# Optimization experiments

Hardware: AMD Instinct MI355X
Metric: run time of the kernel (lower is better)

## Reference

```python
import jax, jax.numpy as jnp
from jax import lax

D_MODEL = 1024
BATCH = 4
SEQ = 8192
DEPTH = 4
DEC_BATCH = 8
DEC_SEQ = 64
PAST_LEN = 2048

CHUNK = 64
N_MIXERS = 2
N_ATTN = (DEPTH + 1) // 2
N_HGRN = DEPTH // 2
N_HEADS = 16
N_KV = 4
HEAD_DIM = 64
GROUP = N_HEADS // N_KV
ROT_DIM = HEAD_DIM // 4
ROPE_THETA = 500000.0
WINDOW = 128
WIN_CHUNKS = WINDOW // CHUNK
Q_DIM = N_HEADS * HEAD_DIM
KV_DIM = N_KV * HEAD_DIM
HG_EXPAND = 128
HG_HEADS = D_MODEL // HG_EXPAND
HG_DK = HG_EXPAND
HG_DV = D_MODEL // HG_HEADS
HG_F = HG_HEADS * HG_DK
D_FF = 4 * D_MODEL
EPS = 1e-5


def rmsnorm(x, g):
    xf = x.astype(jnp.float32)
    y = xf * lax.rsqrt(jnp.mean(xf * xf, axis=-1, keepdims=True) + EPS)
    return (y * g.astype(jnp.float32)).astype(x.dtype)


def rope_partial(x, pos):
    half = ROT_DIM // 2
    inv_freq = ROPE_THETA ** (-(jnp.arange(half, dtype=jnp.float32) * 2.0) / ROT_DIM)
    ang = pos[:, None] * inv_freq[None, :]
    cos = jnp.cos(ang)[None, :, None, :]
    sin = jnp.sin(ang)[None, :, None, :]
    xf = x.astype(jnp.float32)
    x1, x2, rest = xf[..., :half], xf[..., half:ROT_DIM], xf[..., ROT_DIM:]
    out = jnp.concatenate([x1 * cos - x2 * sin, x2 * cos + x1 * sin, rest], axis=-1)
    return out.astype(x.dtype)


def attn_project(h, w_qkv, pos):
    B, T, _ = h.shape
    qkv = h @ w_qkv
    q, k, v = jnp.split(qkv, [Q_DIM, Q_DIM + KV_DIM], axis=-1)
    q = rope_partial(q.reshape(B, T, N_HEADS, HEAD_DIM), pos)
    k = rope_partial(k.reshape(B, T, N_KV, HEAD_DIM), pos)
    v = v.reshape(B, T, N_KV, HEAD_DIM)
    return q, k, v


def banded_sink_attention(q, k, v, valid, sinks):
    B, N, Q = q.shape[:3]
    qg = q.reshape(B, N, Q, N_KV, GROUP, HEAD_DIM)
    s = jnp.einsum('bnqkgd,bnskd->bnkgqs', qg, k,
                   preferred_element_type=jnp.float32) * (HEAD_DIM ** -0.5)
    s = jnp.where(valid[None, :, None, None, None, :], s, -jnp.inf)
    sink = sinks.astype(jnp.float32).reshape(N_KV, GROUP)[None, None, :, :, None, None]
    m = jnp.maximum(jnp.max(s, axis=-1, keepdims=True), sink)
    e = jnp.exp(s - m)
    p = e / (jnp.sum(e, axis=-1, keepdims=True) + jnp.exp(sink - m))
    o = jnp.einsum('bnkgqs,bnskd->bnqkgd', p.astype(v.dtype), v)
    return o.reshape(B, N, Q, N_HEADS, HEAD_DIM)


def swa_prompt(h, w_qkv, w_o, sinks):
    B, T, _ = h.shape
    pos = jnp.arange(T, dtype=jnp.float32)
    q, k, v = attn_project(h, w_qkv, pos)
    nc = T // CHUNK
    qc = q.reshape(B, nc, CHUNK, N_HEADS, HEAD_DIM)
    pad = ((0, 0), (WIN_CHUNKS, 0), (0, 0), (0, 0), (0, 0))
    kp = jnp.pad(k.reshape(B, nc, CHUNK, N_KV, HEAD_DIM), pad)
    vp = jnp.pad(v.reshape(B, nc, CHUNK, N_KV, HEAD_DIM), pad)
    kb = jnp.concatenate([kp[:, w:w + nc] for w in range(WIN_CHUNKS + 1)], axis=2)
    vb = jnp.concatenate([vp[:, w:w + nc] for w in range(WIN_CHUNKS + 1)], axis=2)
    key_chunk = jnp.repeat(jnp.arange(WIN_CHUNKS + 1), CHUNK)
    valid = (jnp.arange(nc)[:, None] + key_chunk[None, :] - WIN_CHUNKS) >= 0
    o = banded_sink_attention(qc, kb, vb, valid, sinks)
    out = o.reshape(B, T, Q_DIM) @ w_o
    return out, k[:, T - WINDOW:], v[:, T - WINDOW:]


def swa_sample(h, cache_k, cache_v, w_qkv, w_o, sinks):
    B, T, _ = h.shape
    pos = PAST_LEN + jnp.arange(T, dtype=jnp.float32)
    q, k, v = attn_project(h, w_qkv, pos)
    keys = jnp.concatenate([cache_k.astype(k.dtype), k], axis=1)
    vals = jnp.concatenate([cache_v.astype(v.dtype), v], axis=1)
    valid = jnp.ones((1, keys.shape[1]), dtype=bool)
    o = banded_sink_attention(q[:, None], keys[:, None], vals[:, None], valid, sinks)
    out = o.reshape(B, T, Q_DIM) @ w_o
    W = cache_k.shape[1]
    return out, keys[:, T:].astype(cache_k.dtype), vals[:, T:].astype(cache_v.dtype)


def hgrn_scan(q, k, v, logf, s0):
    B, T, H, DK = q.shape
    DV = v.shape[-1]
    L = CHUNK if T % CHUNK == 0 else T
    n = T // L

    def to_blocks(a):
        return a.reshape(B, n, L, H, a.shape[-1]).transpose(1, 0, 3, 2, 4)

    causal = jnp.tril(jnp.ones((L, L), dtype=bool))[:, :, None]

    def step(S, blk):
        qb, kb, vb, gb = blk
        b = jnp.cumsum(gb, axis=2)
        diff = b[:, :, :, None, :] - b[:, :, None, :, :]
        decay = jnp.where(causal, jnp.exp(jnp.where(causal, diff, 0.0)), 0.0)
        scores = jnp.einsum('bhtk,bhsk,bhtsk->bhts', qb, kb, decay)
        o = (jnp.einsum('bhts,bhsv->bhtv', scores, vb)
             + jnp.einsum('bhtk,bhkv->bhtv', qb * jnp.exp(b), S))
        b_last = b[:, :, -1:, :]
        S_new = (jnp.exp(b_last[:, :, 0, :])[..., None] * S
                 + jnp.einsum('bhsk,bhsv->bhkv', kb * jnp.exp(b_last - b), vb))
        return S_new, o

    S_fin, o = lax.scan(step, s0, (to_blocks(q), to_blocks(k), to_blocks(v), to_blocks(logf)))
    o = o.transpose(1, 0, 3, 2, 4).reshape(B, T, H, DV)
    return o, S_fin


def hgrn2_mix(h, s0, w_in, lb, out_norm, w_o):
    B, T, _ = h.shape
    z = h @ w_in
    zq, zf, zi, zg = jnp.split(z, [HG_F, 2 * HG_F, 2 * HG_F + D_MODEL], axis=-1)
    q = jax.nn.silu(zq.astype(jnp.float32)).reshape(B, T, HG_HEADS, HG_DK)
    zf = zf.astype(jnp.float32).reshape(B, T, HG_HEADS, HG_DK)
    lbh = lb.reshape(HG_HEADS, HG_DK)
    logf = jnp.log(lbh + (1.0 - lbh) * jax.nn.sigmoid(zf))
    k = (1.0 - lbh) * jax.nn.sigmoid(-zf)
    v = zi.astype(jnp.float32).reshape(B, T, HG_HEADS, HG_DV)
    o, S = hgrn_scan(q, k, v, logf, s0)
    o = rmsnorm(o, out_norm) * jax.nn.silu(zg.astype(jnp.float32).reshape(B, T, HG_HEADS, HG_DV))
    out = o.reshape(B, T, D_MODEL).astype(h.dtype) @ w_o
    return out, S


def sqrelu_mlp(h, w_up, w_down):
    return jnp.square(jax.nn.relu(h @ w_up)) @ w_down


def setup_inputs(seed: int = 0) -> dict:
    key = jax.random.key(seed)
    ks = jax.random.split(key, 20)
    f32 = jnp.float32

    def nrm(k, shape, scale):
        return jax.random.normal(k, shape, f32) * scale

    cache_rows = min(WINDOW, PAST_LEN)
    return {
        "x_prompt": nrm(ks[0], (BATCH, SEQ, D_MODEL), 1.0),
        "x_sample": nrm(ks[1], (DEC_BATCH, DEC_SEQ, D_MODEL), 1.0),
        "cache_k": nrm(ks[2], (N_ATTN, DEC_BATCH, cache_rows, N_KV, HEAD_DIM), 1.0),
        "cache_v": nrm(ks[3], (N_ATTN, DEC_BATCH, cache_rows, N_KV, HEAD_DIM), 1.0),
        "state_s": nrm(ks[4], (N_HGRN, DEC_BATCH, HG_HEADS, HG_DK, HG_DV), 0.5),
        "mixer_norm": 1.0 + nrm(ks[5], (DEPTH, D_MODEL), 0.01),
        "mlp_norm": 1.0 + nrm(ks[6], (DEPTH, D_MODEL), 0.01),
        "attn_w_qkv": nrm(ks[7], (N_ATTN, D_MODEL, Q_DIM + 2 * KV_DIM), D_MODEL ** -0.5),
        "attn_w_o": nrm(ks[8], (N_ATTN, Q_DIM, D_MODEL), Q_DIM ** -0.5),
        "attn_sinks": nrm(ks[9], (N_ATTN, N_HEADS), 0.5),
        "hgrn_w_in": nrm(ks[10], (N_HGRN, D_MODEL, 2 * HG_F + 2 * D_MODEL), D_MODEL ** -0.5),
        "hgrn_lb": nrm(ks[11], (N_HGRN, HG_F), 1.0),
        "hgrn_out_norm": 1.0 + nrm(ks[12], (N_HGRN, HG_DV), 0.01),
        "hgrn_w_o": nrm(ks[13], (N_HGRN, D_MODEL, D_MODEL), D_MODEL ** -0.5),
        "mlp_w_up": nrm(ks[14], (DEPTH, D_MODEL, D_FF), D_MODEL ** -0.5),
        "mlp_w_down": nrm(ks[15], (DEPTH, D_FF, D_MODEL), D_FF ** -0.5),
        "final_norm": 1.0 + nrm(ks[16], (D_MODEL,), 0.01),
    }


def reference(x_prompt, x_sample, cache_k, cache_v, state_s, mixer_norm, mlp_norm,
              attn_w_qkv, attn_w_o, attn_sinks, hgrn_w_in, hgrn_lb, hgrn_out_norm,
              hgrn_w_o, mlp_w_up, mlp_w_down, final_norm):
    yp, ys = x_prompt, x_sample
    lb_all = jnp.cumsum(jax.nn.softmax(hgrn_lb.astype(jnp.float32), axis=0), axis=0)
    lb_all = lb_all - lb_all[0:1]
    kp_l, vp_l, sp_l, ks_l, vs_l, ss_l = [], [], [], [], [], []
    for i in range(DEPTH):
        j = i // N_MIXERS
        hp = rmsnorm(yp, mixer_norm[i])
        hs = rmsnorm(ys, mixer_norm[i])
        if i % N_MIXERS == 0:
            op, kp, vp = swa_prompt(hp, attn_w_qkv[j], attn_w_o[j], attn_sinks[j])
            os_, kn, vn = swa_sample(hs, cache_k[j], cache_v[j], attn_w_qkv[j], attn_w_o[j], attn_sinks[j])
            kp_l.append(kp.astype(cache_k.dtype))
            vp_l.append(vp.astype(cache_v.dtype))
            ks_l.append(kn)
            vs_l.append(vn)
        else:
            s0 = jnp.zeros((yp.shape[0], HG_HEADS, HG_DK, HG_DV), jnp.float32)
            op, sp = hgrn2_mix(hp, s0, hgrn_w_in[j], lb_all[j], hgrn_out_norm[j], hgrn_w_o[j])
            os_, sn = hgrn2_mix(hs, state_s[j].astype(jnp.float32), hgrn_w_in[j], lb_all[j],
                                hgrn_out_norm[j], hgrn_w_o[j])
            sp_l.append(sp.astype(state_s.dtype))
            ss_l.append(sn.astype(state_s.dtype))
        yp = yp + op
        ys = ys + os_
        yp = yp + sqrelu_mlp(rmsnorm(yp, mlp_norm[i]), mlp_w_up[i], mlp_w_down[i])
        ys = ys + sqrelu_mlp(rmsnorm(ys, mlp_norm[i]), mlp_w_up[i], mlp_w_down[i])
    yp = rmsnorm(yp, final_norm)
    ys = rmsnorm(ys, final_norm)
    return (yp, ys, jnp.stack(kp_l), jnp.stack(vp_l), jnp.stack(sp_l),
            jnp.stack(ks_l), jnp.stack(vs_l), jnp.stack(ss_l))
```

## Files before the change

### kernel.hip

```cpp
#include <hip/hip_runtime.h>
#include <hip/hip_cooperative_groups.h>
#include <cstdio>
#include <cstdint>
namespace cg = cooperative_groups;
namespace pg8 {
#define PG8_LAS __attribute__((address_space(3)))
typedef unsigned short bf16_t;
typedef short bf16x8 __attribute__((ext_vector_type(8)));
typedef float f32x4 __attribute__((ext_vector_type(4)));
typedef unsigned u32x4 __attribute__((ext_vector_type(4)));
constexpr int BM = 256, BK = 64, HALF = 128, HTB = HALF * BK * 2  , STAGE_BYTES = 8 * HTB, NXCD = 8, WGM = 8;

__host__ __device__ __forceinline__ int lds_byte(int r, int c) { const int st = (r >> 4) * 2 + (c >> 5), rr = r & 15, cc = c & 31, ob = rr * 64 + cc * 2; return st * 1024 + (ob ^ (((ob >> 9) & 1) << 5)); }
__host__ __device__ __forceinline__ void stage_rc(int b, int& R, int& C) { const int st = b / 1024, sb = b % 1024, swz = sb ^ (((sb >> 9) & 1) << 5); R = (st >> 1) * 16 + swz / 64; C = (st & 1) * 32 + (swz % 64) / 2; }
__host__ __device__ __forceinline__ int perm32(int rho) { const int n = rho >> 4, i = rho & 15; return 8 * (i >> 2) + 4 * n + (i & 3); }

struct Unit { int pm, pn; };
struct Gemm { const bf16_t* A; const bf16_t* Bt; int M, N, K; };

struct StaticOrder {
    int nM, nN, nwg, G, c;
    __host__ __device__ void init(int M, int N, int G_, int c_) { nM = M / BM; nN = N / BM; nwg = nM * nN; G = G_; c = c_; }
    __host__ __device__ bool next(int i, Unit& u) const {
        const long L = (long)i * G + c; if (L >= nwg) return false;
        int wgid = (int)L; { const int q = nwg / NXCD, r = nwg % NXCD, xcd = wgid % NXCD, off = wgid / NXCD; wgid = (xcd < r ? xcd * (q + 1) : r * (q + 1) + (xcd - r) * q) + off; }
        const int nig = WGM * nN, gid = wgid / nig, fm = gid * WGM, gsz = (nM - fm) < WGM ? (nM - fm) : WGM;
        u.pm = fm + ((wgid % nig) % gsz); u.pn = (wgid % nig) / gsz; return true;
    }
    __device__ __forceinline__ void a_ready(const Unit&) const {}
    __device__ __forceinline__ void done(const Unit&) const {}
};

__device__ __forceinline__ unsigned cvt_pk_bf16(float lo, float hi) { unsigned r; asm volatile("v_cvt_pk_bf16_f32 %0, %1, %2" : "=v"(r) : "v"(lo), "v"(hi)); return r; }
typedef float f32x2 __attribute__((ext_vector_type(2)));
template <class Epi, class Sched, bool ALIGN_EPI = false, bool SP2 = false>
__device__ __forceinline__ void gemm_phase(PG8_LAS unsigned char* lds, const Gemm g, const Sched& S, const Epi& E) {
    int tid_ = threadIdx.x; asm volatile("" : "+v"(tid_)); const int tid = tid_, wid = __builtin_amdgcn_readfirstlane(tid >> 6), lane = tid & 63, wr = wid >> 2, wc = wid & 3, fr = lane & 15, fq = lane >> 4;
    const int K = g.K, nt = K / BK;
    unsigned voffA[2], voffB[2];
#pragma unroll
    for (int i = 0; i < 2; ++i) { int R, C; stage_rc(tid * 16 + i * 8192, R, C); const int Rb = Epi::PERM ? ((R & ~31) + perm32(R & 31)) : R;
        voffA[i] = (unsigned)(R * K + C) * 2u; voffB[i] = (unsigned)(Rb * K + C) * 2u; }
    const size_t kstep = (size_t)(BK * 2);
    const size_t hstep = (size_t)HALF * K * 2;
    const size_t tstep = 2 * hstep;
    const unsigned ldsw = (unsigned)wid * 1024u;
    const int aoff = lds_byte(wr * 64 + fr, fq * 8), boff = lds_byte(wc * 32 + fr, fq * 8);
#define PG8_SA(b, h) (((b) * 2 + (h)) * HTB)
#define PG8_SB(b, h) ((4 + (b) * 2 + (h)) * HTB)
#define PG8_STAGE(bufoff, gbase, voff) do { _Pragma("unroll") for (int _i = 0; _i < 2; ++_i) \
        __builtin_amdgcn_global_load_lds((const unsigned*)((const char*)(gbase) + (voff)[_i]), (PG8_LAS unsigned*)(lds + (bufoff) + ldsw + _i * 8192), 16, 0, 0); } while (0)
#define PG8_LDA(dst, b, h) do { _Pragma("unroll") for (int m = 0; m < 4; ++m) _Pragma("unroll") for (int k = 0; k < 2; ++k) dst[m][k] = *(const PG8_LAS bf16x8*)(lds + PG8_SA(b, h) + aoff + m * 2048 + k * 1024); } while (0)
#define PG8_LDB(dst, b, h) do { _Pragma("unroll") for (int n = 0; n < 2; ++n) _Pragma("unroll") for (int k = 0; k < 2; ++k) dst[n][k] = *(const PG8_LAS bf16x8*)(lds + PG8_SB(b, h) + boff + n * 2048 + k * 1024); } while (0)
#define PG8_MMA(ai, bj, At, Bt) do { __builtin_amdgcn_s_setprio(1); _Pragma("unroll") for (int m = 0; m < 4; ++m) _Pragma("unroll") for (int n = 0; n < 2; ++n) _Pragma("unroll") for (int k = 0; k < 2; ++k) \
        acc[ai][bj][m][n] = __builtin_amdgcn_mfma_f32_16x16x32_bf16(Bt[n][k], At[m][k], acc[ai][bj][m][n], 0, 0, 0); __builtin_amdgcn_s_setprio(0); } while (0)
#define PG8_WAIT_V(n) asm volatile("s_waitcnt vmcnt(" #n ")" ::: "memory")
#define PG8_WAIT_L(n) asm volatile("s_waitcnt lgkmcnt(" #n ")" ::: "memory")
#define PG8_BAR __builtin_amdgcn_s_barrier()
#define PG8_SCHED __builtin_amdgcn_sched_barrier(0)
    Unit cur, nxt; int ui = 0;
    if (!S.next(0, cur)) return;
    f32x4 acc[2][2][4][2];
#pragma unroll
    for (int a = 0; a < 2; ++a)
#pragma unroll
        for (int b = 0; b < 2; ++b)
#pragma unroll
            for (int m = 0; m < 4; ++m)
#pragma unroll
                for (int n = 0; n < 2; ++n) acc[a][b][m][n] = (f32x4){0.f, 0.f, 0.f, 0.f};
    bf16x8 At[4][2], B0[2][2], B1[2][2];
    const char* cA = (const char*)g.A + (size_t)cur.pm * tstep; const char* cB = (const char*)g.Bt + (size_t)cur.pn * tstep;
    S.a_ready(cur);
    if constexpr (SP2) {
        PG8_STAGE(PG8_SB(0, 0), cB, voffB); PG8_STAGE(PG8_SB(0, 1), cB + hstep, voffB); PG8_STAGE(PG8_SA(0, 0), cA, voffA); PG8_STAGE(PG8_SA(0, 1), cA + hstep, voffA);
        if (wr == 1) PG8_BAR;
        PG8_WAIT_V(2); PG8_BAR;
        PG8_STAGE(PG8_SB(1, 0), cB + kstep, voffB); PG8_STAGE(PG8_SA(1, 0), cA + kstep, voffA); PG8_STAGE(PG8_SB(1, 1), cB + hstep + kstep, voffB);
        PG8_WAIT_V(6); PG8_BAR;
    } else {
        PG8_STAGE(PG8_SB(0, 0), cB, voffB); PG8_STAGE(PG8_SA(0, 0), cA, voffA); PG8_STAGE(PG8_SB(0, 1), cB + hstep, voffB); PG8_STAGE(PG8_SA(0, 1), cA + hstep, voffA);
        if (wr == 1) PG8_BAR;
        PG8_WAIT_V(4); PG8_BAR;
        PG8_STAGE(PG8_SB(1, 0), cB + kstep, voffB); PG8_STAGE(PG8_SA(1, 0), cA + kstep, voffA); PG8_STAGE(PG8_SB(1, 1), cB + hstep + kstep, voffB);
        PG8_WAIT_V(6); PG8_BAR;
    }
    for (;;) {
        const bool has_next = S.next(ui + 1, nxt);
        const char* nA = has_next ? (const char*)g.A + (size_t)nxt.pm * tstep : cA; const char* nB = has_next ? (const char*)g.Bt + (size_t)nxt.pn * tstep : cB;
        for (int t = 0; t < nt; t += 2) {
            const bool last = (t == nt - 2);
            const char* a1 = cA + (size_t)(t + 1) * kstep;
            const char* a2 = last ? nA : cA + (size_t)(t + 2) * kstep; const char* b2 = last ? nB : cB + (size_t)(t + 2) * kstep;
            const char* a3 = a2 + kstep; const char* b3 = b2 + kstep;
            if (last && has_next) S.a_ready(nxt);
            if constexpr (SP2) {
            PG8_LDB(B0, 0, 0); PG8_LDB(B1, 0, 1); PG8_SCHED; PG8_LDA(At, 0, 0); PG8_STAGE(PG8_SA(1, 1), a1 + hstep, voffA);
            PG8_WAIT_V(8); PG8_WAIT_L(0); PG8_BAR; PG8_MMA(0, 0, At, B0); PG8_MMA(0, 1, At, B1); PG8_BAR; PG8_SCHED;
            PG8_LDA(At, 0, 1); PG8_STAGE(PG8_SB(0, 0), b2, voffB); PG8_STAGE(PG8_SB(0, 1), b2 + hstep, voffB); PG8_STAGE(PG8_SA(0, 0), a2, voffA);
            PG8_WAIT_V(8); PG8_WAIT_L(0); PG8_BAR; PG8_MMA(1, 0, At, B0); PG8_MMA(1, 1, At, B1); PG8_BAR; PG8_SCHED;
            PG8_LDB(B0, 1, 0); PG8_LDB(B1, 1, 1); PG8_SCHED; PG8_LDA(At, 1, 0); PG8_STAGE(PG8_SA(0, 1), a2 + hstep, voffA);
            PG8_WAIT_V(8); PG8_WAIT_L(0); PG8_BAR; PG8_MMA(0, 0, At, B0); PG8_MMA(0, 1, At, B1); PG8_BAR; PG8_SCHED;
            PG8_LDA(At, 1, 1); PG8_STAGE(PG8_SB(1, 0), b3, voffB); PG8_STAGE(PG8_SB(1, 1), b3 + hstep, voffB); PG8_STAGE(PG8_SA(1, 0), a3, voffA);
            PG8_WAIT_V(8); PG8_WAIT_L(0); PG8_BAR; PG8_MMA(1, 0, At, B0); PG8_MMA(1, 1, At, B1); PG8_BAR; PG8_SCHED;
            } else {
            PG8_LDB(B0, 0, 0); PG8_SCHED; PG8_LDA(At, 0, 0); PG8_STAGE(PG8_SA(1, 1), a1 + hstep, voffA);
            PG8_WAIT_L(8); PG8_BAR; PG8_WAIT_L(0); PG8_MMA(0, 0, At, B0); PG8_BAR; PG8_SCHED;
            PG8_LDB(B1, 0, 1); PG8_STAGE(PG8_SB(0, 0), b2, voffB);
            PG8_BAR; PG8_WAIT_L(0); PG8_MMA(0, 1, At, B1); PG8_BAR;
            PG8_LDA(At, 0, 1); PG8_STAGE(PG8_SA(0, 0), a2, voffA);
            PG8_BAR; PG8_WAIT_L(0); PG8_MMA(1, 0, At, B0); PG8_BAR; PG8_SCHED;
            PG8_STAGE(PG8_SB(0, 1), b2 + hstep, voffB);
            PG8_WAIT_V(6); PG8_BAR; PG8_MMA(1, 1, At, B1); PG8_BAR;
            PG8_LDB(B0, 1, 0); PG8_SCHED; PG8_LDA(At, 1, 0); PG8_STAGE(PG8_SA(0, 1), a2 + hstep, voffA);
            PG8_WAIT_L(8); PG8_BAR; PG8_WAIT_L(0); PG8_MMA(0, 0, At, B0); PG8_BAR; PG8_SCHED;
            PG8_LDB(B1, 1, 1); PG8_STAGE(PG8_SB(1, 0), b3, voffB);
            PG8_BAR; PG8_WAIT_L(0); PG8_MMA(0, 1, At, B1); PG8_BAR;
            PG8_LDA(At, 1, 1); PG8_STAGE(PG8_SA(1, 0), a3, voffA);
            PG8_BAR; PG8_WAIT_L(0); PG8_MMA(1, 0, At, B0); PG8_BAR; PG8_SCHED;
            PG8_STAGE(PG8_SB(1, 1), b3 + hstep, voffB);
            PG8_WAIT_V(6); PG8_BAR; PG8_MMA(1, 1, At, B1); PG8_BAR;
            }
        }
        if constexpr (ALIGN_EPI) { if (wr == 0) PG8_BAR; }
        if constexpr (!Epi::AFTER_DRAIN) { E(acc, cur, wr, wc, fr, fq); S.done(cur); }
        if (!has_next) break;
#pragma unroll
        for (int a = 0; a < 2; ++a)
#pragma unroll
            for (int b = 0; b < 2; ++b)
#pragma unroll
                for (int m = 0; m < 4; ++m)
#pragma unroll
                    for (int n = 0; n < 2; ++n) acc[a][b][m][n] = (f32x4){0.f, 0.f, 0.f, 0.f};
        cur = nxt; cA = nA; cB = nB; ++ui;
        if constexpr (ALIGN_EPI) { if (wr == 1) PG8_BAR; }
    }
    PG8_WAIT_V(0);
    if constexpr (!ALIGN_EPI) { if (wr == 0) PG8_BAR; }
    PG8_BAR;
    if constexpr (Epi::AFTER_DRAIN) { E.fused(acc, cur, wr, wc, fr, fq, lds, wid, lane); S.done(cur); }
#undef PG8_SA
#undef PG8_SB
#undef PG8_STAGE
#undef PG8_LDA
#undef PG8_LDB
#undef PG8_MMA
#undef PG8_WAIT_V
#undef PG8_WAIT_L
#undef PG8_BAR
#undef PG8_SCHED
}
}

using pg8::bf16_t; using pg8::bf16x8; using pg8::f32x4; using pg8::u32x4; using pg8::Unit;
typedef unsigned u32x2 __attribute__((ext_vector_type(2)));
typedef unsigned short u16;
constexpr int DM = 1024, MP = 32768, MS = 512, MT = MP + MS, SEQ = 8192;
constexpr float EPS = 1e-5f, LOG2E = 1.4426950408889634f, C2 = 0.125f * 1.4426950408889634f;
constexpr size_t MiB = 1u << 20;
constexpr size_t WS_SS = 492 * MiB, SS_SLOT = (size_t)MT * 16;
constexpr size_t WS_ROPE = 2 * MiB;
constexpr size_t WS_DB = 3 * MiB;
constexpr size_t WS_W = 6 * MiB;
constexpr size_t WS_XB = 100 * MiB;
constexpr size_t WS_UB = 100 * MiB;
constexpr size_t WS_POOL = 232 * MiB;
constexpr size_t ACT = (size_t)MT * DM * 2;
constexpr size_t WS_END = WS_POOL + 4 * ACT;
constexpr size_t OY = 0, OKP = 34078720, OVP = 34340864, OSP = 34603008, OKS = 35651584, OVS = 36175872, OSS = 36700160;
constexpr size_t WM = 1048576;
struct Params { const float* in[17]; float* out; unsigned char* ws; int ph_lo, ph_hi; };
typedef const __attribute__((address_space(4))) Params* KP;
__device__ __forceinline__ KP kargs() { KP k = (KP)__builtin_amdgcn_kernarg_segment_ptr(); asm volatile("" : "+s"(k)); return k; }

__device__ __forceinline__ unsigned pkbf(float lo, float hi) { typedef float f2 __attribute__((ext_vector_type(2))); typedef __bf16 b2 __attribute__((ext_vector_type(2))); f2 v = {lo, hi}; b2 b = __builtin_convertvector(v, b2); return __builtin_bit_cast(unsigned, b); }
__device__ __forceinline__ float bflo(unsigned u) { return __uint_as_float(u << 16); }
__device__ __forceinline__ float bfhi(unsigned u) { return __uint_as_float(u & 0xffff0000u); }
__device__ __forceinline__ float bf2f(u16 u) { return __uint_as_float((unsigned)u << 16); }
__device__ __forceinline__ u16 f2bf(float f) { return (u16)(pkbf(f, 0.f) & 0xffffu); }
__device__ __forceinline__ unsigned pkh(float lo, float hi) { _Float16 a = (_Float16)lo, b = (_Float16)hi; return (unsigned)__builtin_bit_cast(u16, a) | ((unsigned)__builtin_bit_cast(u16, b) << 16); }
__device__ __forceinline__ f32x4 mfma16(bf16x8 a, bf16x8 b, f32x4 c) { return __builtin_amdgcn_mfma_f32_16x16x32_bf16(a, b, c, 0, 0, 0); }
__device__ __forceinline__ int row_pos(int r) { return r < MP ? (r & (SEQ - 1)) : 2048 + ((r - MP) & 63); }
__device__ __forceinline__ float row_rs(const float* ss, int r) { const f32x4* q = (const f32x4*)(ss + (size_t)r * 16); f32x4 a = q[0], b = q[1], c = q[2], d = q[3]; a = (a + b) + (c + d); return rsqrtf(((a[0] + a[1]) + (a[2] + a[3])) * (1.f / 1024.f) + EPS); }
__device__ __forceinline__ float silu(float v) { return v / (1.f + __expf(-v)); }

struct EpiQKV {
    static constexpr bool PERM = true, AFTER_DRAIN = false;
    const float* ss; bf16_t* Q; bf16_t* K; bf16_t* V; const float* rope; float* nkp; float* nvp; float* nks; float* nvs;
    __device__ __forceinline__ void operator()(const f32x4 (&acc)[2][2][4][2], const Unit& u, int wr, int wc, int fr, int fq) const {
        const int pn = u.pn; const bool rot = (pn <= 4) && ((wc & 1) == 0); const float qs = pn < 4 ? C2 : 1.f;
#pragma unroll
        for (int ai = 0; ai < 2; ++ai)
#pragma unroll
            for (int m = 0; m < 4; ++m) {
                int rl = ai * 128 + wr * 64 + m * 16 + fr; asm volatile("" : "+v"(rl)); const int r = u.pm * 256 + rl;
                const float rs = row_rs(ss, r);
                f32x4 cs0 = {1.f, 1.f, 1.f, 1.f}, cs1 = cs0, sn0 = {0.f, 0.f, 0.f, 0.f}, sn1 = sn0;
                if (rot && fq < 2) { const float* t = rope + row_pos(r) * 16; cs0 = *(const f32x4*)t; cs1 = *(const f32x4*)(t + 4); sn0 = *(const f32x4*)(t + 8); sn1 = *(const f32x4*)(t + 12); }
                if (fq == 0) { sn0 = -sn0; sn1 = -sn1; }
                float* nk = nullptr;
                if (pn >= 4) {
                    if (u.pm < 128) { const int t = (u.pm & 31) * 256 + rl; if (t >= 8064) nk = (pn == 4 ? nkp : nvp) + ((size_t)(u.pm >> 5) * 128 + (t - 8064)) * 256; }
                    else { const int rr = r - MP; nk = (pn == 4 ? nks : nvs) + ((size_t)(rr >> 6) * 128 + 64 + (rr & 63)) * 256; }
                }
#pragma unroll
                for (int bj = 0; bj < 2; ++bj) {
                    f32x4 v0 = acc[ai][bj][m][0] * rs, v1 = acc[ai][bj][m][1] * rs;
                    if (rot) {
                        f32x4 p0, p1;
#pragma unroll
                        for (int e = 0; e < 4; ++e) { p0[e] = __shfl_xor(v0[e], 16); p1[e] = __shfl_xor(v1[e], 16); }
                        v0 = v0 * cs0 + p0 * sn0; v1 = v1 * cs1 + p1 * sn1;
                    }
                    v0 = v0 * qs; v1 = v1 * qs;
                    const int cw = bj * 128 + wc * 32 + 8 * fq;
                    bf16_t* dst = pn < 4 ? Q + (size_t)r * 1024 + pn * 256 + cw : (pn == 4 ? K : V) + (size_t)r * 256 + cw;
                    u32x4 w; w.x = pkbf(v0[0], v0[1]); w.y = pkbf(v0[2], v0[3]); w.z = pkbf(v1[0], v1[1]); w.w = pkbf(v1[2], v1[3]);
                    *(u32x4*)dst = w;
                    if (nk) { *(f32x4*)(nk + cw) = v0; *(f32x4*)(nk + cw + 4) = v1; }
                }
                asm volatile("" ::: "memory");
            }
    }
};
struct EpiRes {
    static constexpr bool PERM = false, AFTER_DRAIN = false;
    float* X; bf16_t* XB; float* ssn;
    __device__ __forceinline__ void operator()(const f32x4 (&acc)[2][2][4][2], const Unit& u, int wr, int wc, int fr, int fq) const {
        const int col0 = u.pn * 256 + wc * 32 + 4 * fq;
#pragma unroll
        for (int ai = 0; ai < 2; ++ai)
#pragma unroll
            for (int m = 0; m < 4; ++m) {
                int r = u.pm * 256 + ai * 128 + wr * 64 + m * 16 + fr; asm volatile("" : "+v"(r)); const size_t off = (size_t)r * 1024 + col0; float sq = 0.f;
#pragma unroll
                for (int bj = 0; bj < 2; ++bj)
#pragma unroll
                    for (int n = 0; n < 2; ++n) { const size_t c = off + bj * 128 + n * 16; const f32x4 x = *(const f32x4*)(X + c) + acc[ai][bj][m][n]; *(f32x4*)(X + c) = x;
                        sq += (x[0] * x[0] + x[1] * x[1]) + (x[2] * x[2] + x[3] * x[3]); u32x2 w; w.x = pkbf(x[0], x[1]); w.y = pkbf(x[2], x[3]); *(u32x2*)(XB + c) = w; }
                sq += __shfl_xor(sq, 16); sq += __shfl_xor(sq, 32);
                if (fq == 0) ssn[(size_t)r * 16 + u.pn * 4 + wc] = sq;
                asm volatile("" ::: "memory");
            }
    }
};
struct EpiUp {
    static constexpr bool PERM = true, AFTER_DRAIN = false;
    const float* ss; bf16_t* H;
    __device__ __forceinline__ void operator()(const f32x4 (&acc)[2][2][4][2], const Unit& u, int wr, int wc, int fr, int fq) const {
#pragma unroll
        for (int ai = 0; ai < 2; ++ai)
#pragma unroll
            for (int m = 0; m < 4; ++m) {
                int r = u.pm * 256 + ai * 128 + wr * 64 + m * 16 + fr; asm volatile("" : "+v"(r)); const float rs = row_rs(ss, r);
#pragma unroll
                for (int bj = 0; bj < 2; ++bj) {
                    f32x4 v0 = acc[ai][bj][m][0] * rs, v1 = acc[ai][bj][m][1] * rs;
#pragma unroll
                    for (int e = 0; e < 4; ++e) { const float a = fmaxf(v0[e], 0.f), b = fmaxf(v1[e], 0.f); v0[e] = a * a; v1[e] = b * b; }
                    u32x4 w; w.x = pkbf(v0[0], v0[1]); w.y = pkbf(v0[2], v0[3]); w.z = pkbf(v1[0], v1[1]); w.w = pkbf(v1[2], v1[3]);
                    *(u32x4*)(H + (size_t)r * 4096 + u.pn * 256 + bj * 128 + wc * 32 + 8 * fq) = w;
                }
                asm volatile("" ::: "memory");
            }
    }
};
struct EpiHin {
    static constexpr bool PERM = true, AFTER_DRAIN = false;
    const float* ss; u16* base;
    __device__ __forceinline__ void operator()(const f32x4 (&acc)[2][2][4][2], const Unit& u, int wr, int wc, int fr, int fq) const {
        const int sel = u.pn >> 2; u16* ob = base + (size_t)sel * (ACT / 2);
#pragma unroll
        for (int ai = 0; ai < 2; ++ai)
#pragma unroll
            for (int m = 0; m < 4; ++m) {
                int r = u.pm * 256 + ai * 128 + wr * 64 + m * 16 + fr; asm volatile("" : "+v"(r)); const float rs = row_rs(ss, r);
#pragma unroll
                for (int bj = 0; bj < 2; ++bj) {
                    f32x4 v0 = acc[ai][bj][m][0] * rs, v1 = acc[ai][bj][m][1] * rs; u32x4 w;
                    if (sel == 1) { w.x = pkh(v0[0], v0[1]); w.y = pkh(v0[2], v0[3]); w.z = pkh(v1[0], v1[1]); w.w = pkh(v1[2], v1[3]); }
                    else {
                        if (sel != 2) {
#pragma unroll
                            for (int e = 0; e < 4; ++e) { v0[e] = silu(v0[e]); v1[e] = silu(v1[e]); }
                        }
                        w.x = pkbf(v0[0], v0[1]); w.y = pkbf(v0[2], v0[3]); w.z = pkbf(v1[0], v1[1]); w.w = pkbf(v1[2], v1[3]);
                    }
                    *(u32x4*)(ob + (size_t)r * 1024 + (u.pn & 3) * 256 + bj * 128 + wc * 32 + 8 * fq) = w;
                }
                asm volatile("" ::: "memory");
            }
    }
};

__device__ __forceinline__ void p0_transpose_item(const float* W, const float* g, int K, int N, bf16_t* WT, float* scr, int item, int lane) {
    const int nblk = N / 32, kb = item / nblk, nb = item % nblk, k0 = 64 * kb, n0 = 32 * nb;
#pragma unroll 8
    for (int i = 0; i < 32; ++i) { const int kk = 2 * i + (lane >> 5); const float gs = g ? g[k0 + kk] : 1.f; scr[kk * 33 + (lane & 31)] = W[(size_t)(k0 + kk) * N + n0 + (lane & 31)] * gs; }
    asm volatile("s_waitcnt lgkmcnt(0)" ::: "memory");
    const int c = lane & 7;
#pragma unroll
    for (int jj = 0; jj < 4; ++jj) { const int n = (lane >> 3) + 8 * jj; const float* s = scr + (8 * c) * 33 + n;
        u32x4 o; o.x = pkbf(s[0 * 33], s[1 * 33]); o.y = pkbf(s[2 * 33], s[3 * 33]); o.z = pkbf(s[4 * 33], s[5 * 33]); o.w = pkbf(s[6 * 33], s[7 * 33]);
        *(u32x4*)(WT + (size_t)(n0 + n) * K + k0 + 8 * c) = o; }
    asm volatile("s_waitcnt lgkmcnt(0)" ::: "memory");
}
__device__ __forceinline__ size_t wlayer_base(int layer) { return layer == 0 ? 0 : layer == 1 ? (size_t)(10.5 * WM) : layer == 2 ? (size_t)(23.5 * WM) : (size_t)(34 * WM); }
__device__ __forceinline__ size_t wmat_off(int layer, int which) {
    const size_t b = wlayer_base(layer);
    if (layer & 1) return b + (which == 0 ? 0 : which == 1 ? 4 * WM : which == 2 ? 5 * WM : 9 * WM);
    return b + (which == 0 ? 0 : which == 1 ? (size_t)(1.5 * WM) : which == 2 ? (size_t)(2.5 * WM) : (size_t)(6.5 * WM));
}
__device__ __forceinline__ void prologue(KP pk, char* lds, int vcu, int G) {
// ... 85 lines not shown
#pragma unroll
                for (int dt = 0; dt < 4; ++dt) { const bf16_t* vp = Vt + (16 * dt + l15) * 200 + 32 * kp + 4 * q4; const u32x2 lo = *(const u32x2*)vp, hi = *(const u32x2*)(vp + 16);
                    u32x4 aw; aw.x = lo.x; aw.y = lo.y; aw.z = hi.x; aw.w = hi.y; o[dt] = mfma16(__builtin_bit_cast(bf16x8, aw), pf, o[dt]); } asm volatile("" ::: "memory"); }
            bf16_t* op = Ob + (size_t)(qrow0 + t0 + l15) * 1024 + head * 64 + 4 * q4;
#pragma unroll
            for (int dt = 0; dt < 4; ++dt) { u32x2 ow; ow.x = pkbf(o[dt][0] * rl, o[dt][1] * rl); ow.y = pkbf(o[dt][2] * rl, o[dt][3] * rl); *(u32x2*)(op + 16 * dt) = ow; }
        }
    }
}

__device__ __forceinline__ void hgrn_item(int it, int& m0, int& h) { if (it < 4096) { h = it & 7; m0 = (it >> 10) * 8192 + ((it >> 3) & 127) * 64; } else { const int x = it - 4096; h = x & 7; m0 = MP + (x >> 3) * 64; } }
constexpr int HL_ZS = 0, HL_TOT = 16384, HL_KT = 18432, HL_VT = 36864, HL_QS = 55296, HL_KS = 72704, HL_ST = 90112, HL_SSQ = 124928;

#define HGRN_COMMON() \
    __syncthreads(); \
    _Pragma("unroll") for (int i = 0; i < 2; ++i) { const int ch = tid + 512 * i, row = ch >> 4, cc = ch & 15; const size_t go = (size_t)(m0 + row) * 1024 + h * 128 + 8 * cc; \
        *(u32x4*)(ZS + row * 128 + 8 * cc) = *(const u32x4*)(ZF + go); const u32x4 vv = *(const u32x4*)(VH + go); \
        _Pragma("unroll") for (int e = 0; e < 8; ++e) VT[(8 * cc + e) * 72 + row] = (u16)(vv[e >> 1] >> (16 * (e & 1))); } \
    __syncthreads(); \
    float lbv = 0.f; if (j == 1) { const float a = pk->in[11][h * 128 + k], b = pk->in[11][1024 + h * 128 + k]; lbv = 1.f / (1.f + __expf(a - b)); } \
    const float oml = 1.f - lbv; float kk[16], bl[16]; float cum = 0.f; \
    _Pragma("unroll") for (int i = 0; i < 16; ++i) { const float z = (float)ZS[(16 * seg + i) * 128 + k]; const float ez = __expf(-z), sg = 1.f / (1.f + ez); cum += __logf(lbv + oml * sg); bl[i] = cum; kk[i] = oml * ez * sg; } \
    TOT[seg * 128 + k] = cum; \
    __syncthreads(); \
    const float t0_ = TOT[k], t1_ = TOT[128 + k], t2_ = TOT[256 + k], t3_ = TOT[384 + k]; \
    const float off = seg == 0 ? 0.f : seg == 1 ? t0_ : seg == 2 ? t0_ + t1_ : t0_ + t1_ + t2_; const float b31 = t0_ + t1_;

__device__ __forceinline__ void hgrn_passA(KP pk, char* lds, int j, int vcu, int G) {
    int tid_ = threadIdx.x; asm volatile("" : "+v"(tid_)); const int tid = tid_, lane = tid & 63, w = __builtin_amdgcn_readfirstlane(tid >> 6), l15 = lane & 15, q4 = lane >> 4, k = tid & 127, seg = tid >> 7;
    _Float16* ZS = (_Float16*)(lds + HL_ZS); float* TOT = (float*)(lds + HL_TOT); bf16_t* KT = (bf16_t*)(lds + HL_KT); bf16_t* VT = (bf16_t*)(lds + HL_VT);
    const u16* ZF = (const u16*)(pk->ws + WS_POOL + ACT); const u16* VH = (const u16*)(pk->ws + WS_POOL + 2 * ACT);
    bf16_t* UB = (bf16_t*)(pk->ws + WS_UB); float* DB = (float*)(pk->ws + WS_DB);
    for (int it = vcu; it < 4160; it += G) {
        int m0, h; hgrn_item(it, m0, h);
        HGRN_COMMON()
        { u32x4 w0, w1; unsigned wk[8];
#pragma unroll
          for (int i = 0; i < 8; ++i) wk[i] = pkbf(kk[2 * i] * __expf(b31 - (off + bl[2 * i])), kk[2 * i + 1] * __expf(b31 - (off + bl[2 * i + 1])));
          w0.x = wk[0]; w0.y = wk[1]; w0.z = wk[2]; w0.w = wk[3]; w1.x = wk[4]; w1.y = wk[5]; w1.z = wk[6]; w1.w = wk[7];
          *(u32x4*)(KT + k * 72 + 16 * seg) = w0; *(u32x4*)(KT + k * 72 + 16 * seg + 8) = w1; }
        if (seg == 0) DB[(size_t)it * 128 + k] = __expf(b31 + t2_ + t3_);
        __syncthreads();
        const int kr = 16 * w + l15;
        const bf16x8 b0 = *(const bf16x8*)(KT + kr * 72 + 8 * q4), b1 = *(const bf16x8*)(KT + kr * 72 + 32 + 8 * q4);
        const float sc = __expf(TOT[256 + kr] + TOT[384 + kr]);
        bf16_t* up = UB + (size_t)it * 16384 + kr * 128 + 4 * q4;
#pragma unroll
        for (int vt = 0; vt < 8; ++vt) { const bf16_t* vp = VT + (16 * vt + l15) * 72 + 8 * q4; f32x4 a = {0.f, 0.f, 0.f, 0.f};
            a = mfma16(*(const bf16x8*)vp, b0, a); a = mfma16(*(const bf16x8*)(vp + 32), b1, a);
            u32x2 ow; ow.x = pkbf(a[0] * sc, a[1] * sc); ow.y = pkbf(a[2] * sc, a[3] * sc); *(u32x2*)(up + 16 * vt) = ow; }
    }
}
__device__ __forceinline__ void hgrn_passB(KP pk, int j, int G) {
    int tid_ = threadIdx.x; asm volatile("" : "+v"(tid_)); const int gt = blockIdx.x * 512 + tid_, NTH = G * 512;
    bf16_t* UB = (bf16_t*)(pk->ws + WS_UB); const float* DB = (const float*)(pk->ws + WS_DB);
    for (int e = gt; e < 131072; e += NTH) {
        const int bh = e >> 12, k = (e >> 5) & 127, v4 = e & 31, b = bh >> 3, h = bh & 7;
        f32x4 S = {0.f, 0.f, 0.f, 0.f};
        bf16_t* ub = UB + (size_t)(b * 1024 + h) * 16384 + k * 128 + 4 * v4; const float* db = DB + (size_t)(b * 1024 + h) * 128 + k;
#pragma unroll 1
        for (int c0 = 0; c0 < 128; c0 += 8) {
            u32x2 uu[8]; float d[8];
#pragma unroll
            for (int i = 0; i < 8; ++i) { uu[i] = *(const u32x2*)(ub + (size_t)(c0 + i) * 8 * 16384); d[i] = db[(size_t)(c0 + i) * 1024]; }
#pragma unroll
            for (int i = 0; i < 8; ++i) { u32x2 sw; sw.x = pkbf(S[0], S[1]); sw.y = pkbf(S[2], S[3]); *(u32x2*)(ub + (size_t)(c0 + i) * 8 * 16384) = sw;
                S[0] = d[i] * S[0] + bflo(uu[i].x); S[1] = d[i] * S[1] + bfhi(uu[i].x); S[2] = d[i] * S[2] + bflo(uu[i].y); S[3] = d[i] * S[3] + bfhi(uu[i].y); }
        }
        *(f32x4*)(pk->out + OSP + (size_t)(j * 32 + bh) * 16384 + k * 128 + 4 * v4) = S;
    }
    for (int e = gt; e < 262144; e += NTH) {
        const int sbh = e >> 12, k = (e >> 5) & 127, v4 = e & 31, it = 4096 + sbh; const size_t eo = (size_t)k * 128 + 4 * v4;
        const f32x4 S0 = *(const f32x4*)(pk->in[4] + (size_t)(j * 64 + sbh) * 16384 + eo);
        bf16_t* ub = UB + (size_t)it * 16384 + eo; const u32x2 uu = *(const u32x2*)ub; const float d = DB[(size_t)it * 128 + k];
        u32x2 sw; sw.x = pkbf(S0[0], S0[1]); sw.y = pkbf(S0[2], S0[3]); *(u32x2*)ub = sw;
        f32x4 S; S[0] = d * S0[0] + bflo(uu.x); S[1] = d * S0[1] + bfhi(uu.x); S[2] = d * S0[2] + bflo(uu.y); S[3] = d * S0[3] + bfhi(uu.y);
        *(f32x4*)(pk->out + OSS + (size_t)(j * 64 + sbh) * 16384 + eo) = S;
    }
}
__device__ __forceinline__ void hgrn_passC(KP pk, char* lds, int j, int vcu, int G) {
    int tid_ = threadIdx.x; asm volatile("" : "+v"(tid_)); const int tid = tid_, lane = tid & 63, w = __builtin_amdgcn_readfirstlane(tid >> 6), l15 = lane & 15, q4 = lane >> 4, k = tid & 127, seg = tid >> 7;
    _Float16* ZS = (_Float16*)(lds + HL_ZS); float* TOT = (float*)(lds + HL_TOT); bf16_t* VT = (bf16_t*)(lds + HL_VT);
    bf16_t* QS = (bf16_t*)(lds + HL_QS); bf16_t* KS = (bf16_t*)(lds + HL_KS); bf16_t* ST = (bf16_t*)(lds + HL_ST); float* SSQ = (float*)(lds + HL_SSQ);
    u16* QH = (u16*)(pk->ws + WS_POOL); const u16* ZF = (const u16*)(pk->ws + WS_POOL + ACT); const u16* VH = (const u16*)(pk->ws + WS_POOL + 2 * ACT); const u16* GH = (const u16*)(pk->ws + WS_POOL + 3 * ACT);
    const bf16_t* UB = (const bf16_t*)(pk->ws + WS_UB); const float* onorm = pk->in[12] + j * 128;
    for (int it = vcu; it < 4160; it += G) {
        int m0, h; hgrn_item(it, m0, h);
        float qv[16];
#pragma unroll
        for (int i = 0; i < 16; ++i) qv[i] = bf2f(QH[(size_t)(m0 + 16 * seg + i) * 1024 + h * 128 + k]);
        HGRN_COMMON()
#pragma unroll
        for (int i = 0; i < 16; ++i) { const float bt = off + bl[i]; KS[(16 * seg + i) * 136 + k] = f2bf(kk[i] * __expf(b31 - bt)); QS[(16 * seg + i) * 136 + k] = f2bf(qv[i] * __expf(bt - b31)); }
#pragma unroll
        for (int i = 0; i < 4; ++i) { const int ch = tid + 512 * i, kr = ch >> 4, vc = ch & 15; const float sc = __expf(TOT[kr] + TOT[128 + kr]);
            const u32x4 sv = *(const u32x4*)(UB + (size_t)it * 16384 + kr * 128 + 8 * vc);
#pragma unroll
            for (int e = 0; e < 8; ++e) { const unsigned wv = sv[e >> 1]; const float f = (e & 1) ? bfhi(wv) : bflo(wv); ST[(8 * vc + e) * 136 + kr] = f2bf(f * sc); } }
        __syncthreads();
        const int tt = w & 3, vh = w >> 2;
        bf16x8 qf[4];
#pragma unroll
        for (int ks = 0; ks < 4; ++ks) qf[ks] = *(const bf16x8*)(QS + (16 * tt + l15) * 136 + 32 * ks + 8 * q4);
        f32x4 sc4[4];
#pragma unroll
        for (int st = 0; st < 4; ++st) { f32x4 a = {0.f, 0.f, 0.f, 0.f};
            if (st <= tt) {
#pragma unroll
                for (int ks = 0; ks < 4; ++ks) a = mfma16(*(const bf16x8*)(KS + (16 * st + l15) * 136 + 32 * ks + 8 * q4), qf[ks], a);
                if (st == tt) {
#pragma unroll
                    for (int r = 0; r < 4; ++r) if (4 * q4 + r > l15) a[r] = 0.f;
                }
            }
            sc4[st] = a; }
        f32x4 o[4];
#pragma unroll
        for (int vi = 0; vi < 4; ++vi) { const int vt = 4 * vh + vi; f32x4 a = {0.f, 0.f, 0.f, 0.f};
#pragma unroll
            for (int kp = 0; kp < 2; ++kp) if (2 * kp <= tt) {
                u32x4 pw; pw.x = pkbf(sc4[2 * kp][0], sc4[2 * kp][1]); pw.y = pkbf(sc4[2 * kp][2], sc4[2 * kp][3]); pw.z = pkbf(sc4[2 * kp + 1][0], sc4[2 * kp + 1][1]); pw.w = pkbf(sc4[2 * kp + 1][2], sc4[2 * kp + 1][3]);
                const bf16_t* vp = VT + (16 * vt + l15) * 72 + 32 * kp + 4 * q4; const u32x2 lo = *(const u32x2*)vp, hi = *(const u32x2*)(vp + 16);
                u32x4 aw; aw.x = lo.x; aw.y = lo.y; aw.z = hi.x; aw.w = hi.y; a = mfma16(__builtin_bit_cast(bf16x8, aw), __builtin_bit_cast(bf16x8, pw), a); }
#pragma unroll
            for (int ks = 0; ks < 4; ++ks) a = mfma16(*(const bf16x8*)(ST + (16 * vt + l15) * 136 + 32 * ks + 8 * q4), qf[ks], a);
            o[vi] = a; }
        float sq = 0.f;
#pragma unroll
        for (int vi = 0; vi < 4; ++vi) sq += (o[vi][0] * o[vi][0] + o[vi][1] * o[vi][1]) + (o[vi][2] * o[vi][2] + o[vi][3] * o[vi][3]);
        sq += __shfl_xor(sq, 16); sq += __shfl_xor(sq, 32);
        if (q4 == 0) SSQ[vh * 64 + 16 * tt + l15] = sq;
        __syncthreads();
        const float rn = rsqrtf((SSQ[16 * tt + l15] + SSQ[64 + 16 * tt + l15]) * (1.f / 128.f) + EPS);
#pragma unroll
        for (int vi = 0; vi < 4; ++vi) { const int v0 = 16 * (4 * vh + vi) + 4 * q4; const f32x4 gn = *(const f32x4*)(onorm + v0); const size_t go = (size_t)(m0 + 16 * tt + l15) * 1024 + h * 128 + v0;
            const u32x2 gg = *(const u32x2*)(GH + go); u32x2 ow;
            ow.x = pkbf(o[vi][0] * rn * gn[0] * bflo(gg.x), o[vi][1] * rn * gn[1] * bfhi(gg.x)); ow.y = pkbf(o[vi][2] * rn * gn[2] * bflo(gg.y), o[vi][3] * rn * gn[3] * bfhi(gg.y));
            *(u32x2*)(QH + go) = ow; }
    }
}
__device__ __forceinline__ void final_phase(KP pk, int vcu, int G) {
    int tid_ = threadIdx.x; asm volatile("" : "+v"(tid_)); const int tid = tid_, lane = tid & 63, w = tid >> 6; const int gw = vcu * 8 + w, NGW = G * 8;
    float* X = pk->out + OY; const float* ss = (const float*)(pk->ws + WS_SS) + (size_t)(8 % 3) * SS_SLOT; const float* fn = pk->in[16];
    for (int r = gw; r < MT; r += NGW) { const float rs = row_rs(ss, r);
#pragma unroll
        for (int q = 0; q < 4; ++q) { float* xp = X + (size_t)r * 1024 + 256 * q + 4 * lane; const f32x4 g = *(const f32x4*)(fn + 256 * q + 4 * lane); *(f32x4*)xp = *(const f32x4*)xp * rs * g; } }
}

constexpr int LDS_BYTES = 147456;
constexpr int NPHASE = 26;
#ifndef SKIPMASK
#define SKIPMASK 0
#endif
__global__ void __launch_bounds__(512, 2) fwd_kernel(Params p_unused) {
    extern __shared__ __attribute__((aligned(16))) unsigned char lds[];
    cg::grid_group grid = cg::this_grid();
    const int G = gridDim.x, bx = blockIdx.x; const int vcu = (G % 8 == 0) ? (bx % 8) * (G / 8) + bx / 8 : bx;
    int ph, ph_hi; { KP k0 = kargs(); ph = k0->ph_lo; ph_hi = k0->ph_hi; }
    for (; ph < ph_hi; ++ph) {
        int layer = 0, kind;
        if (ph == 0) kind = 0; else if (ph == NPHASE - 1) kind = 10;
        else { int q = ph - 1; if (q < 5) { layer = 0; kind = 1 + q; } else if (q < 12) { layer = 1; q -= 5; kind = q < 4 ? 6 + q : q - 1; } else if (q < 17) { layer = 2; kind = 1 + (q - 12); } else { layer = 3; q -= 17; kind = q < 4 ? 6 + q : q - 1; } }
        const int j = layer >> 1;
        KP pk = kargs();
        if (kind == 0) { if (!(SKIPMASK & 1)) prologue(pk, (char*)lds, vcu, G); }
        else if (kind == 1 && !(SKIPMASK & 2)) {
            unsigned char* ws = pk->ws; float* out = pk->out; bf16_t* WB = (bf16_t*)(ws + WS_W); float* ssb = (float*)(ws + WS_SS);
            pg8::Gemm g{(bf16_t*)(ws + WS_XB), WB + wmat_off(layer, 0), MT, 1536, 1024}; pg8::StaticOrder S; S.init(MT, 1536, G, bx);
            EpiQKV E{ssb + (size_t)((2 * layer) % 3) * SS_SLOT, (bf16_t*)(ws + WS_POOL), (bf16_t*)(ws + WS_POOL + 2 * ACT), (bf16_t*)(ws + WS_POOL + 2 * ACT) + (size_t)MT * 256, (const float*)(ws + WS_ROPE),
                     out + OKP + (size_t)j * 4 * 128 * 256, out + OVP + (size_t)j * 4 * 128 * 256, out + OKS + (size_t)j * 8 * 128 * 256, out + OVS + (size_t)j * 8 * 128 * 256};
            pg8::gemm_phase<EpiQKV, pg8::StaticOrder, true, true>((PG8_LAS unsigned char*)lds, g, S, E);
        } else if (kind == 2) { if (!(SKIPMASK & 4)) attn_phase(pk, (char*)lds, j, vcu, G); }
        else if ((kind == 3 || kind == 5) && !(SKIPMASK & 8)) {
            unsigned char* ws = pk->ws; bf16_t* WB = (bf16_t*)(ws + WS_W); float* ssb = (float*)(ws + WS_SS);
            const bool dn = kind == 5; const int K = dn ? 4096 : 1024;
            const bf16_t* A = dn ? (const bf16_t*)(ws + WS_POOL) : ((layer & 1) ? (const bf16_t*)(ws + WS_POOL) : (const bf16_t*)(ws + WS_POOL + ACT));
            pg8::Gemm g{A, WB + wmat_off(layer, dn ? 3 : 1), MT, 1024, K}; pg8::StaticOrder S; S.init(MT, 1024, G, bx);
            EpiRes E{pk->out + OY, (bf16_t*)(ws + WS_XB), ssb + (size_t)((2 * layer + (dn ? 2 : 1)) % 3) * SS_SLOT};
            pg8::gemm_phase<EpiRes, pg8::StaticOrder, true, true>((PG8_LAS unsigned char*)lds, g, S, E);
        } else if (kind == 4 && !(SKIPMASK & 16)) {
            unsigned char* ws = pk->ws; bf16_t* WB = (bf16_t*)(ws + WS_W); float* ssb = (float*)(ws + WS_SS);
            pg8::Gemm g{(bf16_t*)(ws + WS_XB), WB + wmat_off(layer, 2), MT, 4096, 1024}; pg8::StaticOrder S; S.init(MT, 4096, G, bx);
            EpiUp E{ssb + (size_t)((2 * layer + 1) % 3) * SS_SLOT, (bf16_t*)(ws + WS_POOL)};
            pg8::gemm_phase<EpiUp, pg8::StaticOrder, true, true>((PG8_LAS unsigned char*)lds, g, S, E);
        } else if (kind == 6 && !(SKIPMASK & 32)) {
            unsigned char* ws = pk->ws; bf16_t* WB = (bf16_t*)(ws + WS_W); float* ssb = (float*)(ws + WS_SS);
            pg8::Gemm g{(bf16_t*)(ws + WS_XB), WB + wmat_off(layer, 0), MT, 4096, 1024}; pg8::StaticOrder S; S.init(MT, 4096, G, bx);
            EpiHin E{ssb + (size_t)((2 * layer) % 3) * SS_SLOT, (u16*)(ws + WS_POOL)};
            pg8::gemm_phase<EpiHin, pg8::StaticOrder, true, true>((PG8_LAS unsigned char*)lds, g, S, E);
        } else if (kind == 7) { if (!(SKIPMASK & 64)) hgrn_passA(pk, (char*)lds, j, vcu, G); }
        else if (kind == 8) { if (!(SKIPMASK & 128)) hgrn_passB(pk, j, G); }
        else if (kind == 9) { if (!(SKIPMASK & 256)) hgrn_passC(pk, (char*)lds, j, vcu, G); }
        else if (kind == 10) { if (!(SKIPMASK & 512)) final_phase(pk, vcu, G); }
        if (ph + 1 < ph_hi) grid.sync();
    }
}

#ifndef MK_PER_PHASE
#define MK_PER_PHASE 0
#endif
extern "C" void kernel_launch(void* const* d_in, const int* in_sizes, int n_in, void* d_out, int out_size, void* d_ws, size_t ws_size, hipStream_t stream) {
    static int grid = 0;
    if (grid == 0) {
        int dev = 0, cus = 0, per_cu = 0;
        hipGetDevice(&dev); hipDeviceGetAttribute(&cus, hipDeviceAttributeMultiprocessorCount, dev);
        hipFuncSetAttribute((const void*)fwd_kernel, hipFuncAttributeMaxDynamicSharedMemorySize, LDS_BYTES);
        hipOccupancyMaxActiveBlocksPerMultiprocessor(&per_cu, (const void*)fwd_kernel, 512, LDS_BYTES);
        (void)hipGetLastError();
        if (per_cu < 1) { fprintf(stderr, "kernel_launch: occupancy query says %d blocks/CU\n", per_cu); per_cu = 1; }
        grid = cus;
        if (n_in != 17 || ws_size < WS_SS + 3 * SS_SLOT * 4) { fprintf(stderr, "kernel_launch: unexpected n_in %d / ws_size %zu (need %zu)\n", n_in, ws_size, (size_t)WS_END); }
    }
    Params p{};
    for (int i = 0; i < 17; ++i) p.in[i] = (const float*)d_in[i];
    p.out = (float*)d_out; p.ws = (unsigned char*)d_ws;
#if MK_PER_PHASE
    for (int ph = 0; ph < NPHASE; ++ph) { p.ph_lo = ph; p.ph_hi = ph + 1; hipLaunchKernelGGL(fwd_kernel, dim3(grid), dim3(512), LDS_BYTES, stream, p); }
#else
    p.ph_lo = 0; p.ph_hi = NPHASE;
    void* args[] = {&p};
    hipError_t e = hipLaunchCooperativeKernel((const void*)fwd_kernel, dim3(grid), dim3(512), args, LDS_BYTES, stream);
    if (e != hipSuccess) fprintf(stderr, "cooperative launch failed: %s (grid %d)\n", hipGetErrorString(e), grid);
#endif
}
```

Measured before the change: 6.115 ms.

## Replace cooperative grid.sync with hierarchical per-XCD atomic barrier

Adds a two-level grid barrier: blocks first count arrivals on a per-XCD counter, then the last arriver of each XCD bumps a top-level counter and generation word, and the other blocks spin on their XCD generation. It replaces grid.sync between phases after the first, with the goal of cutting the cost of cross-die atomic contention at each of the roughly two dozen phase boundaries. Adds a memset of the control area per launch, a spin timeout escape, LDS scratch for cached counts, and probe macros for repeating phases. The risk is subtle memory-ordering or generation-counting bugs, and the memset adds a small launch of its own.

```diff
diff --git a/kernel.hip b/kernel.hip
--- a/kernel.hip
+++ b/kernel.hip
@@ -152,6 +152,74 @@
 #undef PG8_SCHED
 }
 }
+#define LAS __attribute__((address_space(3)))
+#define XB_TMO      128
+#define XB_XCNT(j)  (256  + 64 * (j))
+#define XB_XSUB(j)  (1280 + 64 * (j))
+#define XB_XGEN(j)  (2304 + 64 * (j))
+#define XB_TOP      3328
+#define XB_TOPGEN   3392
+#define XCD_BAR_WORDS 3456
+#define XB_SPIN_CAP (1u << 18)
+
+__device__ __forceinline__ unsigned xb_ld(unsigned* p)              { return __hip_atomic_load(p, __ATOMIC_RELAXED, __HIP_MEMORY_SCOPE_AGENT); }
+__device__ __forceinline__ unsigned xb_add(unsigned* p, unsigned v) { return __hip_atomic_fetch_add(p, v, __ATOMIC_RELAXED, __HIP_MEMORY_SCOPE_AGENT); }
+__device__ __forceinline__ unsigned xb_xcc_id() { return (unsigned)__builtin_amdgcn_s_getreg((3 << 11) | 20) & 0xFu; }
+#define XB_SPIN(cond, bar) do { unsigned _sp = 0; while (cond) { __builtin_amdgcn_s_sleep(1); \
+    if ((++_sp & 255u) == 0u) { if (xb_ld(&(bar)[XB_TMO])) break; if (_sp > XB_SPIN_CAP) { atomicAdd(&(bar)[XB_TMO], 1u); break; } } } } while (0)
+
+struct XcdBarrier {
+    unsigned* bar; unsigned x;
+    volatile LAS unsigned* st;
+};
+
+__device__ __forceinline__ XcdBarrier xcd_barrier_post(unsigned* bar, volatile LAS unsigned* st) {
+    XcdBarrier b; b.bar = bar; b.x = xb_xcc_id(); b.st = st;
+    if (threadIdx.x == 0) (void)xb_add(&bar[XB_XCNT(b.x)], 1u);
+    return b;
+}
+__device__ __forceinline__ void xcd_barrier_complete(unsigned* bar, unsigned x, unsigned& nloc, unsigned& nx) {
+    const unsigned G = gridDim.x * gridDim.y * gridDim.z;
+    unsigned sum, cnt, mine, sp = 0u;
+    for (;;) {
+        sum = 0u; cnt = 0u; mine = 0u;
+#pragma unroll
+        for (unsigned j = 0; j < 16; ++j) { const unsigned c = xb_ld(&bar[XB_XCNT(j)]); sum += c; cnt += (c > 0u) ? 1u : 0u; mine = (j == x) ? c : mine; }
+        if (sum == G) break;
+        __builtin_amdgcn_s_sleep(1);
+        if ((++sp & 255u) == 0u) { if (xb_ld(&bar[XB_TMO])) break; if (sp > XB_SPIN_CAP) { atomicAdd(&bar[XB_TMO], 1u); break; } }
+    }
+    nloc = mine > 0u ? mine : 1u; nx = cnt > 0u ? cnt : 1u;
+}
+
+__device__ __forceinline__ void xcd_barrier(const XcdBarrier& b) {
+    asm volatile("s_waitcnt vmcnt(0)" ::: "memory");
+    __syncthreads();
+    if (threadIdx.x == 0) {
+        unsigned* bar = b.bar;
+        __builtin_amdgcn_s_waitcnt(0);
+        unsigned nloc = b.st[0], nx = b.st[1];
+        if (nloc == 0u) { xcd_barrier_complete(bar, b.x, nloc, nx); b.st[0] = nloc; b.st[1] = nx; }
+        const unsigned old = xb_add(&bar[XB_XSUB(b.x)], 1u);
+        const unsigned gen = old / nloc;
+        if (old + 1u == (gen + 1u) * nloc) {
+            __builtin_amdgcn_fence(__ATOMIC_RELEASE, "agent");
+            asm volatile("s_waitcnt vmcnt(0)" ::: "memory");
+            const unsigned og = xb_add(&bar[XB_TOP], 1u);
+            const unsigned tg = og / nx;
+            if (og + 1u == (tg + 1u) * nx) xb_add(&bar[XB_TOPGEN], 1u);
+            else XB_SPIN(xb_ld(&bar[XB_TOPGEN]) == tg, bar);
+            __builtin_amdgcn_fence(__ATOMIC_ACQUIRE, "agent");
+            xb_add(&bar[XB_XGEN(b.x)], 1u);
+            asm volatile("s_waitcnt vmcnt(0)" ::: "memory");
+        } else {
+            XB_SPIN(xb_ld(&bar[XB_XGEN(b.x)]) == gen, bar);
+            __builtin_amdgcn_fence(__ATOMIC_ACQUIRE, "agent");
+            asm volatile("s_waitcnt vmcnt(0)" ::: "memory");
+        }
+    }
+    __syncthreads();
+}
 
 using pg8::bf16_t; using pg8::bf16x8; using pg8::f32x4; using pg8::u32x4; using pg8::Unit;
 typedef unsigned u32x2 __attribute__((ext_vector_type(2)));
@@ -160,6 +228,7 @@
 constexpr float EPS = 1e-5f, LOG2E = 1.4426950408889634f, C2 = 0.125f * 1.4426950408889634f;
 constexpr size_t MiB = 1u << 20;
 constexpr size_t WS_SS = 492 * MiB, SS_SLOT = (size_t)MT * 16;
+constexpr size_t WS_CTL = 0, CTL_BYTES = 65536;
 constexpr size_t WS_ROPE = 2 * MiB;
 constexpr size_t WS_DB = 3 * MiB;
 constexpr size_t WS_W = 6 * MiB;
@@ -551,16 +620,28 @@
 #ifndef SKIPMASK
 #define SKIPMASK 0
 #endif
+#ifndef PROBE_KIND
+#define PROBE_KIND -1
+#endif
+#ifndef PROBE_REP
+#define PROBE_REP 1
+#endif
 __global__ void __launch_bounds__(512, 2) fwd_kernel(Params p_unused) {
     extern __shared__ __attribute__((aligned(16))) unsigned char lds[];
     cg::grid_group grid = cg::this_grid();
     const int G = gridDim.x, bx = blockIdx.x; const int vcu = (G % 8 == 0) ? (bx % 8) * (G / 8) + bx / 8 : bx;
-    int ph, ph_hi; { KP k0 = kargs(); ph = k0->ph_lo; ph_hi = k0->ph_hi; }
+    volatile LAS unsigned* misc = (volatile LAS unsigned*)((LAS unsigned char*)lds + 131072 + 320);
+    if (threadIdx.x < 64) misc[threadIdx.x] = 0u;
+    __syncthreads();
+    int ph, ph_hi; XcdBarrier bar; { KP k0 = kargs(); ph = k0->ph_lo; ph_hi = k0->ph_hi; bar = xcd_barrier_post((unsigned*)(k0->ws + WS_CTL) + 4096, misc + 8); }
     for (; ph < ph_hi; ++ph) {
         int layer = 0, kind;
         if (ph == 0) kind = 0; else if (ph == NPHASE - 1) kind = 10;
         else { int q = ph - 1; if (q < 5) { layer = 0; kind = 1 + q; } else if (q < 12) { layer = 1; q -= 5; kind = q < 4 ? 6 + q : q - 1; } else if (q < 17) { layer = 2; kind = 1 + (q - 12); } else { layer = 3; q -= 17; kind = q < 4 ? 6 + q : q - 1; } }
         const int j = layer >> 1;
+        int nrep = 1; if (kind == PROBE_KIND) nrep = PROBE_REP;
+        for (int rep = 0; rep < nrep; ++rep) {
+        if (rep) xcd_barrier(bar);
         KP pk = kargs();
         if (kind == 0) { if (!(SKIPMASK & 1)) prologue(pk, (char*)lds, vcu, G); }
         else if (kind == 1 && !(SKIPMASK & 2)) {
@@ -591,7 +672,9 @@
         else if (kind == 8) { if (!(SKIPMASK & 128)) hgrn_passB(pk, j, G); }
         else if (kind == 9) { if (!(SKIPMASK & 256)) hgrn_passC(pk, (char*)lds, j, vcu, G); }
         else if (kind == 10) { if (!(SKIPMASK & 512)) final_phase(pk, vcu, G); }
-        if (ph + 1 < ph_hi) grid.sync();
+        }
+        if (PROBE_KIND == 99 && ph == 3) for (int e = 0; e < PROBE_REP; ++e) xcd_barrier(bar);
+        if (ph + 1 < ph_hi) { if (ph == 0) grid.sync(); else xcd_barrier(bar); }
     }
 }
 
@@ -610,6 +693,7 @@
         grid = cus;
         if (n_in != 17 || ws_size < WS_SS + 3 * SS_SLOT * 4) { fprintf(stderr, "kernel_launch: unexpected n_in %d / ws_size %zu (need %zu)\n", n_in, ws_size, (size_t)WS_END); }
     }
+    (void)hipMemsetAsync((char*)d_ws + WS_CTL, 0, CTL_BYTES, stream);
     Params p{};
     for (int i = 0; i < 17; ++i) p.in[i] = (const float*)d_in[i];
     p.out = (float*)d_out; p.ws = (unsigned char*)d_ws;
```

New measurement: 5.728 ms. 6.3% less time.
